# Kernel tuning notes

Hardware: AMD Instinct MI355X
Metric: run time of the kernel (lower is better)

## Reference

```python
"""Hybrid streaming-encoder trunk: 4 layers of a Griffin-style parallel-branch block.

Each layer:
  h  = RMSNorm(x)
  z  = h @ W_in + b_in     (single combined projection; columns partitioned among
                            mLSTM q/k/v/o/i/f, retention q/k/v/g, and two branch gates)
  branch A: mLSTM matrix memory (4 heads, dk=dv=256), exponential input gate,
            sigmoid forget gate, running-max stabiliser, chunkwise-parallel form;
            q/k pass a causal depthwise conv (width 4) + swish; output = o * headnorm(h)
  branch B: multi-scale retention (4 heads, dk=256, dv=512), per-head decay
            gamma_h = 1 - 2^(-5-h), rotary on q/k, chunkwise-recurrent form;
            output = swish(g) * headnorm(retention)
  merge:    y = sig(gate_A) * (A @ W_bA) + sig(gate_B) * (B @ W_bB);  x += y @ W_out
  channel:  x += relu(RMSNorm(x) @ W1 + b1)^2 @ W2 + b2
  per-layer embedding: x += sigmoid(RMSNorm(x) @ W_pg) * (p[i] @ W_pe)
Final RMSNorm.

Inputs: x (BATCH, SEQ, D_MODEL), p (DEPTH, BATCH, SEQ, 256), per-layer weights stacked
along a leading DEPTH axis. Output: (BATCH, SEQ, D_MODEL).
Both recurrences run forward in time, so every frame reads only itself and earlier frames,
which satisfies the chunk-causal constraint (no frame ever reads a later chunk).
"""
import jax, jax.numpy as jnp
from jax import lax

D_MODEL = 1024
BATCH = 4
SEQ = 8192
DEPTH = 4

CHUNK = 64
PE_DIM = 256
EPS = 1e-6
M_HEADS = 4
M_DK = 256
M_DV = 256
M_QK = M_HEADS * M_DK
M_V = M_HEADS * M_DV
CONV_K = 4
R_HEADS = 4
R_DK = 256
R_DV = 512
R_QK = R_HEADS * R_DK
R_V = R_HEADS * R_DV
ROPE_BASE = 10000.0
D_FF = 4 * D_MODEL
IN_SIZES = (M_QK, M_QK, M_V, M_V, M_HEADS, M_HEADS, R_QK, R_QK, R_V, R_V, D_MODEL, D_MODEL)
N_IN = M_QK * 2 + M_V * 2 + M_HEADS * 2 + R_QK * 2 + R_V * 2 + D_MODEL * 2
F_GATE_OFFSET = M_QK * 2 + M_V * 2 + M_HEADS


def split_cols(z):
    outs = []
    off = 0
    for s in IN_SIZES:
        outs.append(z[..., off:off + s])
        off += s
    return outs


def rmsnorm(x, g):
    xf = x.astype(jnp.float32)
    y = xf * lax.rsqrt(jnp.mean(xf * xf, axis=-1, keepdims=True) + EPS)
    return (y * g.astype(jnp.float32)).astype(x.dtype)


def head_layernorm(y, g, n_heads):
    B, S, W = y.shape
    yf = y.astype(jnp.float32).reshape(B, S, n_heads, W // n_heads)
    mu = jnp.mean(yf, axis=-1, keepdims=True)
    var = jnp.mean(jnp.square(yf - mu), axis=-1, keepdims=True)
    yn = ((yf - mu) * lax.rsqrt(var + EPS)).reshape(B, S, W)
    return yn * g.astype(jnp.float32)


def causal_conv(u, w, b):
    S = u.shape[1]
    up = jnp.pad(u, ((0, 0), (CONV_K - 1, 0), (0, 0)))
    out = b
    for j in range(CONV_K):
        out = out + up[:, j:j + S, :] * w[j]
    return out


def rope(x, cos, sin):
    half = x.shape[-1] // 2
    x1, x2 = x[..., :half], x[..., half:]
    return jnp.concatenate([x1 * cos - x2 * sin, x1 * sin + x2 * cos], axis=-1)


def to_chunks(x, n_heads):
    B, S, W = x.shape
    return x.reshape(B, S // CHUNK, CHUNK, n_heads, W // n_heads).transpose(1, 0, 3, 2, 4)


def gates_to_chunks(g):
    B, S, H = g.shape
    return g.reshape(B, S // CHUNK, CHUNK, H).transpose(1, 0, 3, 2)


def from_chunks(y):
    NC, B, H, L, d = y.shape
    return y.transpose(1, 0, 3, 2, 4).reshape(B, NC * L, H * d)


def mlstm_chunkwise(q, k, v, li, lf):
    """Stabilised mLSTM. q,k: (NC,B,H,L,dk); v: (NC,B,H,L,dv); li: log input gate
    (pre-activation of exp gate), lf: log sigmoid forget gate, both (NC,B,H,L).
    State (C, n, m) with true memory = exp(m) * C."""
    NC, B, H, L, dk = q.shape
    dv = v.shape[-1]
    causal = jnp.tril(jnp.ones((L, L), dtype=bool))

    def step(carry, inp):
        C, n, m = carry
        qc, kc, vc, lic, lfc = inp
        b = jnp.cumsum(lfc, axis=-1)
        log_intra = b[..., :, None] - b[..., None, :] + lic[..., None, :]
        log_intra = jnp.where(causal, log_intra, -jnp.inf)
        log_inter = b + m[..., None]
        m_t = jnp.maximum(log_inter, jnp.max(log_intra, axis=-1))
        d_intra = jnp.exp(log_intra - m_t[..., None])
        d_inter = jnp.exp(log_inter - m_t)
        s = jnp.einsum('bhtd,bhsd->bhts', qc, kc) * d_intra
        num = jnp.einsum('bhts,bhsv->bhtv', s, vc) + d_inter[..., None] * jnp.einsum('bhtd,bhdv->bhtv', qc, C)
        den = jnp.sum(s, axis=-1) + d_inter * jnp.einsum('bhtd,bhd->bht', qc, n)
        h = num / jnp.maximum(jnp.abs(den), jnp.exp(-m_t))[..., None]
        b_end = b[..., -1]
        log_w = b_end[..., None] - b + lic
        m_new = jnp.maximum(b_end + m, jnp.max(log_w, axis=-1))
        w = jnp.exp(log_w - m_new[..., None])
        decay = jnp.exp(b_end + m - m_new)
        C = decay[..., None, None] * C + jnp.einsum('bhsd,bhsv->bhdv', kc * w[..., None], vc)
        n = decay[..., None] * n + jnp.einsum('bhs,bhsd->bhd', w, kc)
        return (C, n, m_new), h

    init = (jnp.zeros((B, H, dk, dv), jnp.float32), jnp.zeros((B, H, dk), jnp.float32),
            jnp.zeros((B, H), jnp.float32))
    _, hs = lax.scan(step, init, (q, k, v, li, lf))
    return hs


def retention_chunkwise(q, k, v, log_gamma):
    """Chunkwise-recurrent retention. q,k: (NC,B,H,L,dk); v: (NC,B,H,L,dv); log_gamma: (H,)."""
    NC, B, H, L, dk = q.shape
    dv = v.shape[-1]
    pos = jnp.arange(L, dtype=jnp.float32)
    diff = pos[:, None] - pos[None, :]
    lg = log_gamma[:, None, None]
    intra = jnp.where(diff >= 0, jnp.exp(jnp.maximum(diff, 0.0) * lg), 0.0)
    inter = jnp.exp((pos + 1.0) * log_gamma[:, None])
    kdec = jnp.exp((L - 1.0 - pos) * log_gamma[:, None])
    cdec = jnp.exp(L * log_gamma)

    def step(R, inp):
        qc, kc, vc = inp
        s = jnp.einsum('bhtd,bhsd->bhts', qc, kc) * intra
        y = jnp.einsum('bhts,bhsv->bhtv', s, vc) + jnp.einsum('bhtd,bhdv->bhtv', qc, R) * inter[..., None]
        R = cdec[:, None, None] * R + jnp.einsum('bhsd,bhsv->bhdv', kc * kdec[..., None], vc)
        return R, y

    _, ys = lax.scan(step, jnp.zeros((B, H, dk, dv), jnp.float32), (q, k, v))
    return ys


def setup_inputs(seed: int = 0) -> dict:
    key = jax.random.key(seed)
    ks = jax.random.split(key, 24)
    f32 = jnp.float32

    def nrm(k, shape, scale):
        return jax.random.normal(k, shape, f32) * scale

    def gain(k, shape):
        return 1.0 + 0.05 * jax.random.normal(k, shape, f32)

    b_in = nrm(ks[4], (DEPTH, N_IN), 0.02)
    f_bias = jnp.linspace(3.0, 6.0, M_HEADS, dtype=f32)[None, :] + nrm(ks[5], (DEPTH, M_HEADS), 0.1)
    b_in = b_in.at[:, F_GATE_OFFSET:F_GATE_OFFSET + M_HEADS].set(f_bias)
    return {
        "x": nrm(ks[0], (BATCH, SEQ, D_MODEL), 1.0),
        "p": nrm(ks[1], (DEPTH, BATCH, SEQ, PE_DIM), 1.0),
        "norm1_g": gain(ks[2], (DEPTH, D_MODEL)),
        "w_in": nrm(ks[3], (DEPTH, D_MODEL, N_IN), D_MODEL ** -0.5),
        "b_in": b_in,
        "conv_w": nrm(ks[6], (DEPTH, CONV_K, 2 * M_QK), CONV_K ** -0.5),
        "conv_b": nrm(ks[7], (DEPTH, 2 * M_QK), 0.02),
        "m_norm_g": gain(ks[8], (DEPTH, M_V)),
        "r_norm_g": gain(ks[9], (DEPTH, R_V)),
        "w_bm": nrm(ks[10], (DEPTH, M_V, D_MODEL), M_V ** -0.5),
        "w_br": nrm(ks[11], (DEPTH, R_V, D_MODEL), R_V ** -0.5),
        "w_out": nrm(ks[12], (DEPTH, D_MODEL, D_MODEL), D_MODEL ** -0.5),
        "norm2_g": gain(ks[13], (DEPTH, D_MODEL)),
        "w_ff1": nrm(ks[14], (DEPTH, D_MODEL, D_FF), D_MODEL ** -0.5),
        "b_ff1": nrm(ks[15], (DEPTH, D_FF), 0.02),
        "w_ff2": nrm(ks[16], (DEPTH, D_FF, D_MODEL), D_FF ** -0.5),
        "b_ff2": nrm(ks[17], (DEPTH, D_MODEL), 0.02),
        "norm3_g": gain(ks[18], (DEPTH, D_MODEL)),
        "w_pe_gate": nrm(ks[19], (DEPTH, D_MODEL, D_MODEL), D_MODEL ** -0.5),
        "w_pe": nrm(ks[20], (DEPTH, PE_DIM, D_MODEL), PE_DIM ** -0.5),
        "final_g": gain(ks[21], (D_MODEL,)),
    }


def reference(x, p, norm1_g, w_in, b_in, conv_w, conv_b, m_norm_g, r_norm_g, w_bm, w_br,
              w_out, norm2_g, w_ff1, b_ff1, w_ff2, b_ff2, norm3_g, w_pe_gate, w_pe, final_g):
    B, S, _ = x.shape
    dt = x.dtype
    f32 = jnp.float32
    pos = jnp.arange(S, dtype=f32)
    inv_freq = ROPE_BASE ** (-jnp.arange(0, R_DK, 2, dtype=f32) / R_DK)
    ang = pos[:, None] * inv_freq[None, :]
    cos = jnp.cos(ang)[:, None, :]
    sin = jnp.sin(ang)[:, None, :]
    log_gamma = jnp.log(1.0 - jnp.exp2(-5.0 - jnp.arange(R_HEADS, dtype=f32)))

    for i in range(DEPTH):
        h = rmsnorm(x, norm1_g[i])
        z = h @ w_in[i] + b_in[i]
        _, _, mv, mo, mi, mf, rq, rk, rv, rg, gm, gr = split_cols(z)
        qk = jax.nn.silu(causal_conv(z[..., :2 * M_QK], conv_w[i], conv_b[i]))
        mq = qk[..., :M_QK] * (M_DK ** -0.5)
        mk = qk[..., M_QK:]

        hm = mlstm_chunkwise(
            to_chunks(mq.astype(f32), M_HEADS), to_chunks(mk.astype(f32), M_HEADS),
            to_chunks(mv.astype(f32), M_HEADS),
            gates_to_chunks(mi.astype(f32)), gates_to_chunks(jax.nn.log_sigmoid(mf.astype(f32))))
        hm = from_chunks(hm)
        y_m = (jax.nn.sigmoid(mo.astype(f32)) * head_layernorm(hm, m_norm_g[i], M_HEADS)).astype(dt)

        rq4 = rope(rq.astype(f32).reshape(B, S, R_HEADS, R_DK), cos, sin)
        rk4 = rope(rk.astype(f32).reshape(B, S, R_HEADS, R_DK), cos, sin) * (R_DK ** -0.5)
        hr = retention_chunkwise(
            to_chunks(rq4.reshape(B, S, R_QK), R_HEADS), to_chunks(rk4.reshape(B, S, R_QK), R_HEADS),
            to_chunks(rv.astype(f32), R_HEADS), log_gamma)
        hr = from_chunks(hr)
        y_r = (jax.nn.silu(rg.astype(f32)) * head_layernorm(hr, r_norm_g[i], R_HEADS)).astype(dt)

        merged = jax.nn.sigmoid(gm) * (y_m @ w_bm[i]) + jax.nn.sigmoid(gr) * (y_r @ w_br[i])
        x = x + merged @ w_out[i]

        h2 = rmsnorm(x, norm2_g[i])
        x = x + jnp.square(jax.nn.relu(h2 @ w_ff1[i] + b_ff1[i])) @ w_ff2[i] + b_ff2[i]

        h3 = rmsnorm(x, norm3_g[i])
        x = x + jax.nn.sigmoid(h3 @ w_pe_gate[i]) * (p[i] @ w_pe[i])

    return rmsnorm(x, final_g)
```

## Files before the change

### kernel.hip

```cpp
#include <hip/hip_runtime.h>
#include <hip/hip_cooperative_groups.h>
#include <cstdio>
#include <cstdint>
namespace cg = cooperative_groups;

#define LAS __attribute__((address_space(3)))
typedef unsigned short bf16_t;
typedef short bf16x8 __attribute__((ext_vector_type(8)));
typedef short s16x4 __attribute__((ext_vector_type(4)));
typedef float f32x4 __attribute__((ext_vector_type(4)));
typedef float f32x2 __attribute__((ext_vector_type(2)));
typedef unsigned u32x4 __attribute__((ext_vector_type(4)));
typedef unsigned u32x2 __attribute__((ext_vector_type(2)));

constexpr int XL_OFF = 131072, XL_SZ = 1280;
constexpr int NTOK = 32768, DM = 1024, SEQ = 8192, NLAYER = 4, NIN = 12296, ZW = 7168, FF = 4096, PED = 256;
constexpr float EPS = 1e-6f;
constexpr size_t MiB = 1u << 20;
constexpr size_t WS_W1 = 0, WS_WY = 15 * MiB, WS_WGM = 21 * MiB, WS_WGR = 23 * MiB, WS_WBM = 25 * MiB, WS_WBR = 27 * MiB, WS_WOUT = 31 * MiB,
                 WS_WFF1 = 33 * MiB, WS_WFF2 = 41 * MiB, WS_WPG = 49 * MiB, WS_WPE = 51 * MiB, WS_PB = 52 * MiB, WS_XB0 = 68 * MiB, WS_XB1 = 132 * MiB,
                 WS_MG = 196 * MiB, WS_GATES = 260 * MiB, WS_SS0 = 261 * MiB, WS_SS1 = 263 * MiB, WS_HSTAT = 265 * MiB, WS_ROPE = 281 * MiB, WS_Z = 289 * MiB,
                 WS_GV = 737 * MiB, WS_CTL = 739 * MiB, WS_WY1 = 740 * MiB, WS_WGM1 = 746 * MiB, WS_WGR1 = 748 * MiB, WS_END = 750 * MiB;
constexpr int LDS_BYTES = 155648;

struct Params {
    const float *x, *p, *norm1_g, *w_in, *b_in, *conv_w, *conv_b, *m_norm_g, *r_norm_g, *w_bm, *w_br, *w_out, *norm2_g, *w_ff1, *b_ff1, *w_ff2, *b_ff2,
        *norm3_g, *w_pe_gate, *w_pe, *final_g;
    float* out; unsigned char* ws;
};

__device__ __forceinline__ int lane_id_fresh() { unsigned z = 0u; asm volatile("" : "+v"(z)); return (int)__builtin_amdgcn_mbcnt_hi(~0u, __builtin_amdgcn_mbcnt_lo(~0u, z)); }
__device__ __forceinline__ unsigned cvt_pk_bf16(float lo, float hi) { unsigned r; asm volatile("v_cvt_pk_bf16_f32 %0, %1, %2" : "=v"(r) : "v"(lo), "v"(hi)); return r; }
__device__ __forceinline__ float bflo(unsigned u) { return __uint_as_float(u << 16); }
__device__ __forceinline__ float bfhi(unsigned u) { return __uint_as_float(u & 0xffff0000u); }
__device__ __forceinline__ float sigmoidf_(float v) { return 1.f / (1.f + __expf(-v)); }
__device__ __forceinline__ f32x4 sigmoid4(f32x4 v) { return (f32x4){sigmoidf_(v[0]), sigmoidf_(v[1]), sigmoidf_(v[2]), sigmoidf_(v[3])}; }
__device__ __forceinline__ u32x2 pack4(f32x4 v) { u32x2 w; w.x = cvt_pk_bf16(v[0], v[1]); w.y = cvt_pk_bf16(v[2], v[3]); return w; }
__device__ __forceinline__ u32x4 pack8(f32x4 a, f32x4 b) { u32x4 w; w.x = cvt_pk_bf16(a[0], a[1]); w.y = cvt_pk_bf16(a[2], a[3]); w.z = cvt_pk_bf16(b[0], b[1]); w.w = cvt_pk_bf16(b[2], b[3]); return w; }
#define LDS_WAIT() asm volatile("s_waitcnt lgkmcnt(0)" ::: "memory")

constexpr int BM = 256, BK = 64, HALF = 128, HTB = HALF * BK * 2, STAGE_BYTES = 8 * HTB, NXCD = 8, WGM = 8;
__device__ __forceinline__ int lds_byte(int r, int c) { const int st = (r >> 4) * 2 + (c >> 5), rr = r & 15, cc = c & 31, ob = rr * 64 + cc * 2; return st * 1024 + (ob ^ (((ob >> 9) & 1) << 5)); }
__device__ __forceinline__ int perm32(int rho) { const int n = rho >> 4, i = rho & 15; return 8 * (i >> 2) + 4 * n + (i & 3); }
__device__ __forceinline__ void stage_rc(int b, int& R, int& C) { const int st = b / 1024, sb = b % 1024, swz = sb ^ (((sb >> 9) & 1) << 5); R = (st >> 1) * 16 + swz / 64; C = (st & 1) * 32 + (swz % 64) / 2; }

struct UnitD { const char* A; const char* B; unsigned lda, ldb; int nt, pm, pn, sub; };
struct SubG { const char* A; const char* B; unsigned lda, ldb; int nt; };
struct TileOrder {
    int nM, nN, nwg, G, c;
    __device__ void init(int M, int N, int G_, int c_) { nM = M / BM; nN = N / BM; nwg = nM * nN; G = G_; c = c_; }
    __device__ bool tile(int i, int& pm, int& pn) const {
        const long L = (long)i * G + c; if (L >= nwg) return false;
        int wgid = (int)L; { const int q = nwg / NXCD, r = nwg % NXCD, xcd = wgid % NXCD, off = wgid / NXCD; wgid = (xcd < r ? xcd * (q + 1) : r * (q + 1) + (xcd - r) * q) + off; }
        const int nig = WGM * nN, gid = wgid / nig, fm = gid * WGM, gsz = (nM - fm) < WGM ? (nM - fm) : WGM;
        pm = fm + ((wgid % nig) % gsz); pn = (wgid % nig) / gsz; return true;
    }
};
template <int NSUB> struct Sched {
// ... 60 lines not shown
    for (;;) {
        const bool has_next = S.next(ui + 1, nxt);
        const char* nA = has_next ? nxt.A : cA; const char* nB = has_next ? nxt.B : cB;
        const unsigned nlda = has_next ? nxt.lda : cur.lda, nldb = has_next ? nxt.ldb : cur.ldb;
        const size_t hA = (size_t)HALF * cur.lda, hB = (size_t)HALF * cur.ldb, nhA = (size_t)HALF * nlda, nhB = (size_t)HALF * nldb;
        const int nt = cur.nt;
        for (int t = 0; t < nt; t += 2) {
            const bool last = (t == nt - 2);
            const char* a1 = cA + (size_t)(t + 1) * kstep;
            const char* a2 = last ? nA : cA + (size_t)(t + 2) * kstep; const char* b2 = last ? nB : cB + (size_t)(t + 2) * kstep;
            const char* a3 = a2 + kstep; const char* b3 = b2 + kstep;
            const unsigned la2 = last ? nlda : cur.lda, lb2 = last ? nldb : cur.ldb;
            const size_t ha2 = last ? nhA : hA, hb2 = last ? nhB : hB;
            PG8_LDB(B0, 0, 0); PG8_LDB(B1, 0, 1); PG8_SCHED; PG8_LDA(At, 0, 0); PG8_STAGE(PG8_SA(1, 1), a1 + hA, cur.lda);
            PG8_WAIT_VX(); PG8_WAIT_L(0); PG8_BAR; PG8_MMA(0, 0, At, B0); PG8_MMA(0, 1, At, B1); PG8_BAR; PG8_SCHED;
            PG8_LDA(At, 0, 1); PG8_STAGEB(PG8_SB(0, 0), b2, lb2); PG8_STAGEB(PG8_SB(0, 1), b2 + hb2, lb2); PG8_STAGE(PG8_SA(0, 0), a2, la2);
            PG8_WAIT_VX(); PG8_WAIT_L(0); PG8_BAR; PG8_MMA(1, 0, At, B0); PG8_MMA(1, 1, At, B1); PG8_BAR; PG8_SCHED;
            PG8_LDB(B0, 1, 0); PG8_LDB(B1, 1, 1); PG8_SCHED; PG8_LDA(At, 1, 0); PG8_STAGE(PG8_SA(0, 1), a2 + ha2, la2);
            PG8_WAIT_VX(); PG8_WAIT_L(0); PG8_BAR; PG8_MMA(0, 0, At, B0); PG8_MMA(0, 1, At, B1); PG8_BAR; PG8_SCHED;
            PG8_LDA(At, 1, 1); PG8_STAGEB(PG8_SB(1, 0), b3, lb2); PG8_STAGEB(PG8_SB(1, 1), b3 + hb2, lb2); PG8_STAGE(PG8_SA(1, 0), a3, la2);
            PG8_WAIT_V(8); PG8_WAIT_L(0); PG8_BAR; PG8_MMA(1, 0, At, B0); PG8_MMA(1, 1, At, B1); PG8_BAR; PG8_SCHED;
        }
        if (wr == 0) PG8_BAR;
        (void)E(acc, cur, wr, wc, fr, fq, xl + (ui & 1) * XL_SZ);
        if (has_next) E.pre(nxt, PRE_TID(), xl + ((ui + 1) & 1) * XL_SZ);
        if (!has_next) break;
#pragma unroll
        for (int a = 0; a < 2; ++a)
#pragma unroll
            for (int b = 0; b < 2; ++b)
#pragma unroll
                for (int m = 0; m < 4; ++m)
#pragma unroll
                    for (int n = 0; n < 2; ++n) acc[a][b][m][n] = (f32x4){0.f, 0.f, 0.f, 0.f};
        cur = nxt; cA = nA; cB = nB; ++ui;
        if (wr == 1) PG8_BAR;
    }
    PG8_WAIT_V(0);
    PG8_BAR;
#undef PG8_SA
#undef PG8_SB
#undef PG8_STAGE
#undef PG8_STAGEB
#undef PG8_STAGE_
#undef PG8_LDA
#undef PG8_LDB
// ... 39 lines not shown

__device__ __forceinline__ void unpack8(const u32x4 w, f32x4& a, f32x4& b) { a = (f32x4){bflo(w.x), bfhi(w.x), bflo(w.y), bfhi(w.y)}; b = (f32x4){bflo(w.z), bfhi(w.z), bflo(w.w), bfhi(w.w)}; }
template <bool BIAS, bool GATED>
__device__ __forceinline__ int x_update(const AccT& acc, const UnitD& u, int wr, int wc, int fr, int fq, const bf16_t* xin, bf16_t* xout, float* ss, const float* bias, const bf16_t* gate) {
    f32x4 bv[2][2];
    FOR_BJ FOR_N bv[bj][n] = BIAS ? *(const f32x4*)(bias + COL(bj, n)) : (f32x4){0.f, 0.f, 0.f, 0.f};
    FOR_AI {
#pragma unroll
      for (int mh = 0; mh < 2; ++mh) {
        u32x4 xv[4][2], gv[4][2];
#pragma unroll
        for (int m = mh * 2; m < mh * 2 + 2; ++m) FOR_BJ {
            const size_t o = (size_t)ROW(ai, m) * DM + COL(bj, 0);
            xv[m][bj] = *(const u32x4*)(xin + o);
            if (GATED) gv[m][bj] = *(const u32x4*)(gate + o);
        }
#pragma unroll
        for (int m = mh * 2; m < mh * 2 + 2; ++m) {
            const int row = ROW(ai, m);
            float part = 0.f;
            FOR_BJ {
                f32x4 x0, x1; unpack8(xv[m][bj], x0, x1);
                f32x4 a0 = acc[ai][bj][m][0], a1 = acc[ai][bj][m][1];
                if (GATED) { f32x4 g0, g1; unpack8(gv[m][bj], g0, g1); a0 = a0 * g0; a1 = a1 * g1; }
                if (BIAS) { a0 = a0 + bv[bj][0]; a1 = a1 + bv[bj][1]; }
                const f32x4 r0 = x0 + a0, r1 = x1 + a1;
                part += ((r0[0] * r0[0] + r0[1] * r0[1]) + (r0[2] * r0[2] + r0[3] * r0[3])) + ((r1[0] * r1[0] + r1[1] * r1[1]) + (r1[2] * r1[2] + r1[3] * r1[3]));
                *(u32x4*)(xout + (size_t)row * DM + COL(bj, 0)) = pack8(r0, r1);
            }
            part += __shfl_xor(part, 16); part += __shfl_xor(part, 32);
            if (fq == 0) ss[(size_t)row * 16 + u.pn * 4 + wc] = part;
        }
        asm volatile("" ::: "memory");
      }
    }
    return 16;
}

struct EpiIn {
    const float* ss; const float* bin; bf16_t* Z; float* gates; const float* ropec;
    __device__ __forceinline__ void pre(const UnitD& nu, int tid, LAS float* xb) const {
        pre_rstd(ss, nu, tid, xb);
        if (tid < 64) { const int c = tid * 4, col = nu.pn * BM + c;
            const f32x4 b = (nu.pn < 28) ? *(const f32x4*)(bin + (col < 3072 ? col : col + 1032)) : (c < 8 ? *(const f32x4*)(bin + 4096 + c) : (f32x4){0.f, 0.f, 0.f, 0.f});
            *(LAS f32x4*)(xb + 768 + c) = b; }
    }
    __device__ __forceinline__ int operator()(const AccT& acc, const UnitD& u, int wr, int wc, int fr, int fq, const LAS float* xb) const {
        f32x4 bv[2][2];
        FOR_BJ FOR_N bv[bj][n] = XB_BI(bj, n);
        float rs[2][4];
        FOR_AI FOR_M rs[ai][m] = XB_RS(ai, m);
        if (u.pn < 28) {
            if (u.pn >= 12 && u.pn < 20) {
                const float sc = u.pn >= 16 ? 0.0625f : 1.f;
                const float* ropes = ropec + (size_t)SEQ * 128;
                FOR_AI {
#pragma unroll
                    for (int mh = 0; mh < 2; ++mh) {
                        f32x4 cv[2][2], sv[2][2];
#pragma unroll
                        for (int mm = 0; mm < 2; ++mm) FOR_N { const size_t o = (size_t)(ROW(ai, mh * 2 + mm) & (SEQ - 1)) * 128 + wc * 32 + fq * 8 + n * 4; cv[mm][n] = *(const f32x4*)(ropec + o); sv[mm][n] = *(const f32x4*)(ropes + o); }
#pragma unroll
                        for (int mm = 0; mm < 2; ++mm) {
                            const int m = mh * 2 + mm;
                            f32x4 o1[2], o2[2];
                            FOR_N {
                                const f32x4 x1 = acc[ai][0][m][n] * rs[ai][m] + bv[0][n], x2 = acc[ai][1][m][n] * rs[ai][m] + bv[1][n];
                                o1[n] = (x1 * cv[mm][n] - x2 * sv[mm][n]) * sc; o2[n] = (x1 * sv[mm][n] + x2 * cv[mm][n]) * sc;
                            }
                            bf16_t* zr = Z + (size_t)ROW(ai, m) * ZW;
                            *(u32x4*)(zr + COL(0, 0)) = pack8(o1[0], o1[1]);
                            *(u32x4*)(zr + COL(1, 0)) = pack8(o2[0], o2[1]);
                        }
                        asm volatile("" ::: "memory");
                    }
                }
            } else {
                FOR_AI FOR_M FOR_BJ *(u32x4*)(Z + (size_t)ROW(ai, m) * ZW + COL(bj, 0)) = pack8(acc[ai][bj][m][0] * rs[ai][m] + bv[bj][0], acc[ai][bj][m][1] * rs[ai][m] + bv[bj][1]);
            }
            return 16;
        } else {
            const f32x4 b0 = bv[0][0], b1 = bv[0][1];
            if (wc == 0 && fq == 0) { FOR_AI FOR_M { float* gp = gates + (size_t)ROW(ai, m) * 8; *(f32x4*)gp = acc[ai][0][m][0] * rs[ai][m] + b0; *(f32x4*)(gp + 4) = acc[ai][0][m][1] * rs[ai][m] + b1; } }
            return 0;
        }
    }
};
struct EpiY {
    const float* ss; const float* bin; bf16_t* Z; const float* hstat; const float* mg; const float* rg;
    __device__ __forceinline__ void pre(const UnitD& nu, int tid, LAS float* xb) const {
        pre_rstd(ss, nu, tid, xb);
        const bool isM = nu.pn < 4; const int hidx = isM ? nu.pn : 4 + ((nu.pn - 4) >> 1);
        const float invw = __builtin_bit_cast(float, __builtin_amdgcn_readfirstlane(isM ? 0x3b800000 : 0x3b000000));
        const float* hp = hstat + ((size_t)(nu.pm * BM + (tid >> 1)) * 8 + hidx) * 16 + (tid & 1) * 8;
        f32x4 t = (f32x4){0.f, 0.f, 0.f, 0.f};
        if (!(isM && (tid & 1))) t = *(const f32x4*)hp + *(const f32x4*)(hp + 4);
        float sm = t[0] + t[2], q = t[1] + t[3];
        sm += __shfl_xor(sm, 1); q += __shfl_xor(q, 1);
        if ((tid & 1) == 0) { const float mu = sm * invw; xb[256 + (tid >> 1)] = mu; xb[512 + (tid >> 1)] = rsqrtf(fmaxf(q * invw - mu * mu, 0.f) + EPS); }
        pre_vec(bin + (isM ? 3072 : 7176) + nu.pn * BM, tid, xb + 768);
        pre_vec((isM ? mg : rg - 1024) + nu.pn * BM, tid, xb + 1024);
    }
    __device__ __forceinline__ int operator()(const AccT& acc, const UnitD& u, int wr, int wc, int fr, int fq, const LAS float* xb) const {
        const bool isM = u.pn < 4;
        FOR_AI {
            float rs[4], mu[4], hr[4];
            FOR_M { rs[m] = XB_RS(ai, m); mu[m] = XB_MU(ai, m); hr[m] = XB_HR(ai, m); }
            FOR_M {
                u32x4 hv[2];
                FOR_BJ { const int col = COL(bj, 0); hv[bj] = *(const u32x4*)(Z + (size_t)ROW(ai, m) * ZW + (isM ? 2048 + col : col + 4096)); }
                FOR_BJ {
                    const int col = COL(bj, 0);
                    const u32x4 w = hv[bj];
                    f32x4 hh[2];
                    FOR_N {
                        const f32x4 g = acc[ai][bj][m][n] * rs[m] + XB_BI(bj, n);
                        f32x4 gate = sigmoid4(g);
                        if (!isM) gate = gate * g;
                        const unsigned w0 = n ? w.z : w.x, w1 = n ? w.w : w.y;
                        const f32x4 h = (f32x4){bflo(w0), bfhi(w0), bflo(w1), bfhi(w1)};
                        hh[n] = (h - mu[m]) * hr[m] * XB_GN(bj, n) * gate;
                    }
                    *(u32x4*)(Z + (size_t)ROW(ai, m) * ZW + (isM ? 2048 + col : col + 4096)) = pack8(hh[0], hh[1]);
                }
                asm volatile("" ::: "memory");
            }
        }
        return 16;
    }
};
struct EpiMerge {
    const float* ss; const float* bin; bf16_t* Z; bf16_t* MG; int sub0;
    __device__ __forceinline__ void pre(const UnitD& nu, int tid, LAS float* xb) const {
        const int sub = nu.sub + sub0;
        if (sub == 0 || sub == 2) { pre_rstd(ss, nu, tid, xb); pre_vec(bin + (sub == 0 ? 10248 : 11272) + nu.pn * BM, tid, xb + 768); }
    }
    __device__ __forceinline__ int operator()(const AccT& acc, const UnitD& u, int wr, int wc, int fr, int fq, const LAS float* xb) const {
        const int sub = u.sub + sub0;
        if (sub == 0 || sub == 2) {
            const int toff = (sub == 0) ? 0 : 1024;
            f32x4 bv[2][2];
            FOR_BJ FOR_N bv[bj][n] = XB_BI(bj, n);
            float rs[2][4];
            FOR_AI FOR_M rs[ai][m] = XB_RS(ai, m);
            FOR_AI FOR_M FOR_BJ *(u32x4*)(Z + (size_t)ROW(ai, m) * ZW + toff + COL(bj, 0)) = pack8(sigmoid4(acc[ai][bj][m][0] * rs[ai][m] + bv[bj][0]), sigmoid4(acc[ai][bj][m][1] * rs[ai][m] + bv[bj][1]));
        } else if (sub == 1) {
            FOR_AI {
#pragma unroll
                for (int mh = 0; mh < 2; ++mh) {
                    u32x4 tv[2][2];
#pragma unroll
                    for (int mm = 0; mm < 2; ++mm) FOR_BJ tv[mm][bj] = *(const u32x4*)(Z + (size_t)ROW(ai, mh * 2 + mm) * ZW + COL(bj, 0));
#pragma unroll
                    for (int mm = 0; mm < 2; ++mm) FOR_BJ { const int m = mh * 2 + mm; f32x4 t0, t1; unpack8(tv[mm][bj], t0, t1); *(u32x4*)(Z + (size_t)ROW(ai, m) * ZW + COL(bj, 0)) = pack8(t0 * acc[ai][bj][m][0], t1 * acc[ai][bj][m][1]); }
                    asm volatile("" ::: "memory");
                }
            }
        } else {
            FOR_AI {
#pragma unroll
                for (int mh = 0; mh < 2; ++mh) {
                    u32x4 ta[2][2], tb[2][2];
#pragma unroll
                    for (int mm = 0; mm < 2; ++mm) FOR_BJ { const bf16_t* zr = Z + (size_t)ROW(ai, mh * 2 + mm) * ZW + COL(bj, 0); ta[mm][bj] = *(const u32x4*)zr; tb[mm][bj] = *(const u32x4*)(zr + 1024); }
#pragma unroll
                    for (int mm = 0; mm < 2; ++mm) FOR_BJ {
                        const int m = mh * 2 + mm;
                        f32x4 a0, a1, b0, b1; unpack8(ta[mm][bj], a0, a1); unpack8(tb[mm][bj], b0, b1);
                        *(u32x4*)(MG + (size_t)ROW(ai, m) * DM + COL(bj, 0)) = pack8(a0 + b0 * acc[ai][bj][m][0], a1 + b1 * acc[ai][bj][m][1]);
                    }
                    asm volatile("" ::: "memory");
                }
            }
        }
        return 16;
    }
};
struct EpiX {
    const bf16_t* xin; bf16_t* xout; float* ss; const float* bias;
    __device__ __forceinline__ void pre(const UnitD&, int, LAS float*) const {}
    __device__ __forceinline__ int operator()(const AccT& acc, const UnitD& u, int wr, int wc, int fr, int fq, const LAS float* xb) const {
        if (bias) return x_update<true, false>(acc, u, wr, wc, fr, fq, xin, xout, ss, bias, nullptr);
        return x_update<false, false>(acc, u, wr, wc, fr, fq, xin, xout, ss, nullptr, nullptr);
    }
};
struct EpiFF1 {
    const float* ss; const float* b1; bf16_t* H;
    __device__ __forceinline__ void pre(const UnitD& nu, int tid, LAS float* xb) const { pre_rstd(ss, nu, tid, xb); pre_vec(b1 + nu.pn * BM, tid, xb + 768); }
    __device__ __forceinline__ int operator()(const AccT& acc, const UnitD& u, int wr, int wc, int fr, int fq, const LAS float* xb) const {
        f32x4 bv[2][2];
        FOR_BJ FOR_N bv[bj][n] = XB_BI(bj, n);
        float rs[2][4];
        FOR_AI FOR_M rs[ai][m] = XB_RS(ai, m);
        FOR_AI FOR_M FOR_BJ {
            f32x4 vv[2];
            FOR_N {
                f32x4 v = acc[ai][bj][m][n] * rs[ai][m] + bv[bj][n];
                v = (f32x4){fmaxf(v[0], 0.f), fmaxf(v[1], 0.f), fmaxf(v[2], 0.f), fmaxf(v[3], 0.f)};
                vv[n] = v * v;
            }
            *(u32x4*)(H + (size_t)ROW(ai, m) * FF + COL(bj, 0)) = pack8(vv[0], vv[1]);
        }
        return 16;
    }
};
struct EpiPE {
    const float* ssr; bf16_t* T; const bf16_t* xin; bf16_t* xout; float* ssw;
    __device__ __forceinline__ void pre(const UnitD& nu, int tid, LAS float* xb) const { if (nu.sub == 0) pre_rstd(ssr, nu, tid, xb); }
    __device__ __forceinline__ int operator()(const AccT& acc, const UnitD& u, int wr, int wc, int fr, int fq, const LAS float* xb) const {
        if (u.sub == 0) {
            float rs[2][4];
            FOR_AI FOR_M rs[ai][m] = XB_RS(ai, m);
            FOR_AI FOR_M FOR_BJ *(u32x4*)(T + (size_t)ROW(ai, m) * DM + COL(bj, 0)) = pack8(sigmoid4(acc[ai][bj][m][0] * rs[ai][m]), sigmoid4(acc[ai][bj][m][1] * rs[ai][m]));
            return 16;
        }
        return x_update<false, true>(acc, u, wr, wc, fr, fq, xin, xout, ssw, nullptr, T);
    }
};

__device__ __forceinline__ void tr_item(const float* W, int ldw, int col0, const float* gs, int K, bf16_t* WT, int nrow0, LAS float* scr, int kb, int lane, int nvalid) {
    const int k0 = 64 * kb;
#pragma unroll 8
    for (int i = 0; i < 32; ++i) {
        const int kk = 2 * i + (lane >> 5), n = lane & 31;
        float v = (n < nvalid) ? W[(size_t)(k0 + kk) * ldw + col0 + n] : 0.f;
        if (gs) v *= gs[k0 + kk];
        scr[kk * 33 + n] = v;
    }
    LDS_WAIT(); asm volatile("" ::: "memory");
    const int c = lane & 7;
#pragma unroll
    for (int j = 0; j < 4; ++j) {
        const int n = (lane >> 3) + 8 * j; const LAS float* s = scr + (8 * c) * 33 + n;
        u32x4 o; o.x = cvt_pk_bf16(s[0 * 33], s[1 * 33]); o.y = cvt_pk_bf16(s[2 * 33], s[3 * 33]); o.z = cvt_pk_bf16(s[4 * 33], s[5 * 33]); o.w = cvt_pk_bf16(s[6 * 33], s[7 * 33]);
        *(u32x4*)(WT + (size_t)(nrow0 + n) * K + k0 + 8 * c) = o;
    }
// ... 65 lines not shown
            for (int o = 1; o < 64; o <<= 1) s += __shfl_xor(s, o);
            if (lane < 16) ss[(size_t)row * 16 + lane] = (lane == 0) ? s : 0.f;
        }
        float* rc = (float*)(ws + WS_ROPE); float* rsn = rc + (size_t)SEQ * 128;
        for (int i = (vcu * 512 + tid); i < SEQ * 128; i += G * 512) {
            const int pos = i >> 7, j = i & 127;
            const double invf = exp2(-(double)j * (13.287712379549449 / 128.0));
            double ang = (double)pos * invf;
            const double k = rint(ang * 0.15915494309189535);
            ang = ang - k * 6.283185307179586;
            const float af = (float)ang;
            rc[i] = cosf(af); rsn[i] = sinf(af);
        }
    }
}

constexpr int QP = 544, VP = 144, VRP = 208, OBP = 336;
constexpr int S_Q = 0, S_K = 34816, S_ST = 69632, S_VT = 113152, S_VW = 126464, S_P = 139776, S_VEC = 148992;
static_assert(S_K == 64 * QP && S_ST == 2 * 64 * QP && S_VT == S_ST + 80 * QP && S_VW == S_VT + 64 * VRP && S_P == S_VW + 64 * VRP && S_VEC == S_P + 64 * VP && S_VEC + 1024 <= LDS_BYTES - 64, "scan LDS map");
__device__ __forceinline__ s16x4 tr_read(const LAS unsigned char* p) {
    typedef short v4i16_t __attribute__((ext_vector_type(4)));
    return __builtin_bit_cast(s16x4, __builtin_amdgcn_ds_read_tr16_b64_v4i16((LAS v4i16_t*)p));
}

#define MFMA16(a, b, c) __builtin_amdgcn_mfma_f32_16x16x32_bf16((a), (b), (c), 0, 0, 0)
__device__ __forceinline__ void prescan_phase(const Params& P, int l, bf16_t* QC, bf16_t* KC, const bf16_t* XB, const float* ss, LAS unsigned char* lds, int vcu, int G, const int tid) {
    const int lane = tid & 63, wave = __builtin_amdgcn_readfirstlane(tid >> 6);
    bf16_t* Z = (bf16_t*)(P.ws + WS_Z);
    const int gt = vcu * 512 + tid, NT = G * 512;
    for (int it = gt; it < (NTOK / 4) * 256; it += NT) {
        const int cc = it & 255, tgp = it >> 8, ch = cc * 8, mat = ch >> 10, rowb = 4 * tgp, pos0 = rowb & (SEQ - 1);
        const float* cw = P.conv_w + (size_t)l * 8192 + ch; const float* cb = P.conv_b + (size_t)l * 2048 + ch;
        u32x4 raw[7];
#pragma unroll
        for (int i = 0; i < 7; ++i) {
            raw[i] = (u32x4){0u, 0u, 0u, 0u};
            if (pos0 - 3 + i >= 0) raw[i] = *(const u32x4*)(Z + (size_t)(rowb - 3 + i) * ZW + ch);
        }
        f32x4 wv[4][2], bb[2];
#pragma unroll
        for (int j = 0; j < 4; ++j) { wv[j][0] = *(const f32x4*)(cw + j * 2048); wv[j][1] = *(const f32x4*)(cw + j * 2048 + 4); }
        bb[0] = *(const f32x4*)cb; bb[1] = *(const f32x4*)(cb + 4);
        bf16_t* dst = (mat ? KC : QC) + (size_t)rowb * 1024 + (ch & 1023);
        const float sc = mat ? 1.f : 0.0625f;
#pragma unroll
        for (int tt = 0; tt < 4; ++tt) {
            f32x4 o0 = bb[0], o1 = bb[1];
#pragma unroll
            for (int j = 0; j < 4; ++j) {
                const u32x4 rw = raw[tt + j];
                o0 = o0 + wv[j][0] * (f32x4){bflo(rw.x), bfhi(rw.x), bflo(rw.y), bfhi(rw.y)};
                o1 = o1 + wv[j][1] * (f32x4){bflo(rw.z), bfhi(rw.z), bflo(rw.w), bfhi(rw.w)};
            }
            o0 = o0 * sigmoid4(o0) * sc; o1 = o1 * sigmoid4(o1) * sc;
            u32x4 pk; pk.x = cvt_pk_bf16(o0[0], o0[1]); pk.y = cvt_pk_bf16(o0[2], o0[3]); pk.z = cvt_pk_bf16(o1[0], o1[1]); pk.w = cvt_pk_bf16(o1[2], o1[3]);
            *(u32x4*)(dst + (size_t)tt * 1024) = pk;
        }
    }
    {
        const int r = lane & 15, q = lane >> 4;
        const bf16_t* Wg = (const bf16_t*)(P.ws + WS_W1) + (size_t)7168 * DM;
        const float* bin = P.b_in + (size_t)l * NIN;
        LAS float* gsc = (LAS float*)lds;
        f32x4* GV = (f32x4*)(P.ws + WS_GV);
        for (int blk = vcu; blk < NTOK / 128; blk += G) {
            const int rowt = blk * 128 + wave * 16 + r;
            f32x4 acc = (f32x4){0.f, 0.f, 0.f, 0.f};
            const bf16_t* wp = Wg + (size_t)r * DM + q * 8; const bf16_t* xp = XB + (size_t)rowt * DM + q * 8;
#pragma unroll 16
            for (int kk = 0; kk < 32; ++kk) acc = MFMA16(*(const bf16x8*)(wp + kk * 32), *(const bf16x8*)(xp + kk * 32), acc);
            const f32x4 bv = (q < 2) ? *(const f32x4*)(bin + 4096 + 4 * q) : (f32x4){0.f, 0.f, 0.f, 0.f};
            const f32x4 pv = *(const f32x4*)(ss + (size_t)rowt * 16 + q * 4);
            float sq = (pv[0] + pv[1]) + (pv[2] + pv[3]);
            sq += __shfl_xor(sq, 16); sq += __shfl_xor(sq, 32);
            const float rs = rsqrtf(sq * (1.f / DM) + EPS);
            if (q < 2) {
#pragma unroll
                for (int j = 0; j < 4; ++j) gsc[(4 * q + j) * 128 + wave * 16 + r] = acc[j] * rs + bv[j];
            }
            __syncthreads();
            {
                const int c = wave >> 2, h = wave & 3;
                const float li = gsc[h * 128 + c * 64 + lane], mf = gsc[(4 + h) * 128 + c * 64 + lane];
                const float lf = fminf(mf, 0.f) - log1pf(expf(-fabsf(mf)));
                float bcs = lf;
#pragma unroll
                for (int o = 1; o < 64; o <<= 1) { const float v = __shfl_up(bcs, o); if (lane >= o) bcs += v; }
                const float a = li - bcs;
                float pm = a;
#pragma unroll
                for (int o = 1; o < 64; o <<= 1) { const float v = __shfl_up(pm, o); if (lane >= o) pm = fmaxf(pm, v); }
                GV[(size_t)(blk * 128 + c * 64 + lane) * 4 + h] = (f32x4){a, pm, bcs, 0.f};
            }
            __syncthreads();
        }
    }
}

__device__ __forceinline__ void scan_phase(const Params& P, int l, const bf16_t* QC, const bf16_t* KC, LAS unsigned char* lds, int vcu, const int tid) {
    if (vcu >= 192) return;
    const int lane = tid & 63, wid = __builtin_amdgcn_readfirstlane(tid >> 6), r = lane & 15, q = lane >> 4;
    const bool isM = vcu < 64;
    int bh, slice; if (isM) { bh = vcu >> 2; slice = vcu & 3; } else { const int t = vcu - 64; bh = t >> 3; slice = t & 7; }
    const int b = bh >> 2, h = bh & 3;
    const int vcol = isM ? 2048 + h * 256 + slice * 64 : 5120 + h * 512 + slice * 64;
    const int hidx = isM ? h : 4 + h;
    bf16_t* Z = (bf16_t*)(P.ws + WS_Z);
    const f32x4* GV = (const f32x4*)(P.ws + WS_GV);
    float* hstat = (float*)(P.ws + WS_HSTAT);
    const bf16_t* qsrc = isM ? QC + (size_t)b * SEQ * 1024 + h * 256 : Z + (size_t)b * SEQ * ZW + 3072 + h * 256;
    const bf16_t* ksrc = isM ? KC + (size_t)b * SEQ * 1024 + h * 256 : Z + (size_t)b * SEQ * ZW + 4096 + h * 256;
    const size_t qkp = isM ? 1024 : ZW;
    LAS unsigned char* SQ = lds + S_Q; LAS unsigned char* SK = lds + S_K; LAS unsigned char* SST = lds + S_ST; LAS unsigned char* SVT = lds + S_VT;
    LAS unsigned char* SVW = lds + S_VW; LAS unsigned char* SP = lds + S_P; LAS unsigned char* OB = lds + S_Q;
    LAS float* vecU = (LAS float*)(lds + S_VEC); LAS float* vecA = vecU + 64; LAS float* vecDI = vecU + 128; LAS float* vecEN = vecU + 192;
    { unsigned zz = 0u; asm volatile("" : "+v"(zz)); const u32x4 z4 = (u32x4){zz, zz, zz, zz};
      for (int i = tid; i < (S_P - S_ST) / 16; i += 512) *(LAS u32x4*)(SST + i * 16) = z4; }
    __syncthreads();
// ... 236 lines not shown
    bf16_t* WGRc = (bf16_t*)(ws + ((lq & 1) ? WS_WGR1 : WS_WGR)); bf16_t* WGRn = (bf16_t*)(ws + ((lq & 1) ? WS_WGR : WS_WGR1)); \
    (void)Z; (void)MG; (void)gates; (void)hstat; (void)XBc; (void)XBn; (void)ssc; (void)ssn; (void)bin; (void)WYc; (void)WYn; (void)WGMc; (void)WGMn; (void)WGRc; (void)WGRn
#define OPQ() int tq = wave * 64 + lane_id_fresh(), vcuq = vcu, Gq = G; asm volatile("" : "+s"(vcuq), "+s"(Gq))
__global__ void __launch_bounds__(512, 2) fwd_megakernel(Params P) {
    extern __shared__ __attribute__((aligned(16))) unsigned char lds_raw[];
    LAS unsigned char* lds = (LAS unsigned char*)lds_raw;
    cg::grid_group grid = cg::this_grid();
    const int G = gridDim.x, bx = blockIdx.x;
    const int vcu = (G % 8 == 0) ? (bx % 8) * (G / 8) + bx / 8 : bx;
    const int wave = __builtin_amdgcn_readfirstlane((int)threadIdx.x >> 6);
    unsigned* barw = (unsigned*)(P.ws + WS_CTL);
    volatile LAS unsigned* bst = (volatile LAS unsigned*)(lds + LDS_BYTES - 64);
    { const int tid0 = threadIdx.x; if (bx == 0) for (int i = tid0; i < XCD_BAR_WORDS; i += 512) barw[i] = 0u;
      if (tid0 < 2) bst[tid0] = 0u; }
    XcdBarrier xbar; xbar.bar = barw; xbar.x = 0; xbar.st = bst;
    bool posted = false;
#define LANEID() ((int)__builtin_amdgcn_mbcnt_hi(~0u, __builtin_amdgcn_mbcnt_lo(~0u, 0u)))
#define GSYNC() do { const bool t0_ = (wave == 0) && (lane_id_fresh() == 0); if (!posted) { grid.sync(); xbar = xcd_barrier_post(barw, bst, t0_); posted = true; } else xcd_barrier(xbar, t0_); } while (0)
    { OPQ(); prep0_phase(P, vcuq, Gq, tq); }
    for (int l = 0; l < NLAYER; ++l) {
        if (l == 0) { { LQ(); OPQ(); prep_phase(P, 0, 0, WYc, WGMc, WGRc, lds, vcuq * 8, Gq * 8, tq); } GSYNC(); }
        if (PH(1)) {
            LQ();
            Sched<1> S; S.T.init(NTOK, 7168, G, bx);
            S.g0 = SubG{(const char*)XBc, (const char*)(ws + WS_W1), 2048u, 2048u, 16}; S.g1 = S.g0; S.g2 = S.g0; S.g3 = S.g0;
            EpiIn E{ssc, bin, Z, gates, (const float*)(ws + WS_ROPE)};
            { OPQ(); gemm_phase(lds, S, E, tq); }
        }
        GSYNC();
        if (PH(2)) { LQ(); OPQ(); prescan_phase(P, lq, MG, XBn, XBc, ssc, lds, vcuq, Gq, tq); pconv_phase(P, lq, vcuq * 8, Gq * 8, tq); }
        GSYNC();
        if (PH(2)) { LQ(); OPQ(); scan_phase(P, lq, MG, XBn, lds, vcuq, tq); }
        if (vcu >= 192) {   LQ();
            { OPQ(); prep_phase(P, lq, 1, WYn, WGMn, WGRn, lds, (vcuq - 192) * 8, 512, tq); }
            if (lq + 1 < NLAYER) { OPQ(); prep_phase(P, lq + 1, 0, WYn, WGMn, WGRn, lds, (vcuq - 192) * 8, 512, tq); }
            __syncthreads();
            Sched<1> S; S.T.init(NTOK, 1024, 64, vcu - 192);
            S.g0 = SubG{(const char*)XBc, (const char*)WGMc, 2048u, 2048u, 16}; S.g1 = S.g0; S.g2 = S.g0; S.g3 = S.g0;
            EpiMerge E{ssc, bin, Z, MG, 0};
            { OPQ(); gemm_phase(lds, S, E, tq); }
        }
        GSYNC();
        if (PH(3)) {
            LQ();
            Sched<1> S; S.T.init(NTOK, 3072, G, bx);
            S.g0 = SubG{(const char*)XBc, (const char*)WYc, 2048u, 2048u, 16}; S.g1 = S.g0; S.g2 = S.g0; S.g3 = S.g0;
            EpiY E{ssc, bin, Z, hstat, P.m_norm_g + lq * 1024, P.r_norm_g + lq * 2048};
            { OPQ(); gemm_phase(lds, S, E, tq); }
        }
        GSYNC();
        if (PH(4)) {
            LQ();
            Sched<3> S; S.T.init(NTOK, 1024, G, bx);
// ... 89 lines not shown
```

Measured before the change: 10.26 ms.

## Fold gate projection into input GEMM and hand-schedule epilogue FMAs

Widens the input-projection GEMM from 7168 to 7424 columns so the mLSTM input/forget gate logits come out of the main GEMM epilogue. Prescan then reads precomputed gates instead of running its own small per-block MFMA projection with LDS staging and block syncs. The GEMM epilogues are also rewritten with inline-asm FMA/mul/add helpers, and sigmoid now uses a fast reciprocal. This adds an extra column tile to the big GEMM, plus hard s_nop padding before each epilogue, and the asm volatile helpers block compiler scheduling.

```diff
diff --git a/kernel.hip b/kernel.hip
--- a/kernel.hip
+++ b/kernel.hip
@@ -33,7 +33,19 @@
 __device__ __forceinline__ unsigned cvt_pk_bf16(float lo, float hi) { unsigned r; asm volatile("v_cvt_pk_bf16_f32 %0, %1, %2" : "=v"(r) : "v"(lo), "v"(hi)); return r; }
 __device__ __forceinline__ float bflo(unsigned u) { return __uint_as_float(u << 16); }
 __device__ __forceinline__ float bfhi(unsigned u) { return __uint_as_float(u & 0xffff0000u); }
-__device__ __forceinline__ float sigmoidf_(float v) { return 1.f / (1.f + __expf(-v)); }
+__device__ __forceinline__ float fma_s(float a, float b, float c) { float r; asm volatile("v_fma_f32 %0, %1, %2, %3" : "=v"(r) : "v"(a), "v"(b), "v"(c)); return r; }
+__device__ __forceinline__ float mul_s(float a, float b) { float r; asm volatile("v_mul_f32_e32 %0, %1, %2" : "=v"(r) : "v"(a), "v"(b)); return r; }
+__device__ __forceinline__ float add_s(float a, float b) { float r; asm volatile("v_add_f32_e32 %0, %1, %2" : "=v"(r) : "v"(a), "v"(b)); return r; }
+__device__ __forceinline__ float sub_s(float a, float b) { float r; asm volatile("v_sub_f32_e32 %0, %1, %2" : "=v"(r) : "v"(a), "v"(b)); return r; }
+__device__ __forceinline__ float relu_s(float a) { float r; asm volatile("v_max_f32_e32 %0, 0, %1" : "=v"(r) : "v"(a)); return r; }
+__device__ __forceinline__ f32x4 fma4s(f32x4 a, float s, f32x4 c) { return (f32x4){fma_s(a[0], s, c[0]), fma_s(a[1], s, c[1]), fma_s(a[2], s, c[2]), fma_s(a[3], s, c[3])}; }
+__device__ __forceinline__ f32x4 fma4(f32x4 a, f32x4 b, f32x4 c) { return (f32x4){fma_s(a[0], b[0], c[0]), fma_s(a[1], b[1], c[1]), fma_s(a[2], b[2], c[2]), fma_s(a[3], b[3], c[3])}; }
+__device__ __forceinline__ f32x4 mul4(f32x4 a, f32x4 b) { return (f32x4){mul_s(a[0], b[0]), mul_s(a[1], b[1]), mul_s(a[2], b[2]), mul_s(a[3], b[3])}; }
+__device__ __forceinline__ f32x4 mul4s(f32x4 a, float s) { return (f32x4){mul_s(a[0], s), mul_s(a[1], s), mul_s(a[2], s), mul_s(a[3], s)}; }
+__device__ __forceinline__ f32x4 add4(f32x4 a, f32x4 b) { return (f32x4){add_s(a[0], b[0]), add_s(a[1], b[1]), add_s(a[2], b[2]), add_s(a[3], b[3])}; }
+__device__ __forceinline__ f32x4 sub4s(f32x4 a, float s) { return (f32x4){sub_s(a[0], s), sub_s(a[1], s), sub_s(a[2], s), sub_s(a[3], s)}; }
+__device__ __forceinline__ f32x4 relu4(f32x4 a) { return (f32x4){relu_s(a[0]), relu_s(a[1]), relu_s(a[2]), relu_s(a[3])}; }
+__device__ __forceinline__ float sigmoidf_(float v) { float r = __builtin_amdgcn_rcpf(1.f + __expf(-v)); asm volatile("s_nop 1" : "+v"(r)); return r; }
 __device__ __forceinline__ f32x4 sigmoid4(f32x4 v) { return (f32x4){sigmoidf_(v[0]), sigmoidf_(v[1]), sigmoidf_(v[2]), sigmoidf_(v[3])}; }
 __device__ __forceinline__ u32x2 pack4(f32x4 v) { u32x2 w; w.x = cvt_pk_bf16(v[0], v[1]); w.y = cvt_pk_bf16(v[2], v[3]); return w; }
 __device__ __forceinline__ u32x4 pack8(f32x4 a, f32x4 b) { u32x4 w; w.x = cvt_pk_bf16(a[0], a[1]); w.y = cvt_pk_bf16(a[2], a[3]); w.z = cvt_pk_bf16(b[0], b[1]); w.w = cvt_pk_bf16(b[2], b[3]); return w; }
@@ -140,6 +152,7 @@
             PG8_WAIT_V(8); PG8_WAIT_L(0); PG8_BAR; PG8_MMA(1, 0, At, B0); PG8_MMA(1, 1, At, B1); PG8_BAR; PG8_SCHED;
         }
         if (wr == 0) PG8_BAR;
+        asm volatile("s_nop 15\n\ts_nop 7" ::: "memory");
         (void)E(acc, cur, wr, wc, fr, fq, xl + (ui & 1) * XL_SZ);
         if (has_next) E.pre(nxt, PRE_TID(), xl + ((ui + 1) & 1) * XL_SZ);
         if (!has_next) break;
@@ -225,10 +238,12 @@
             FOR_BJ {
                 f32x4 x0, x1; unpack8(xv[m][bj], x0, x1);
                 f32x4 a0 = acc[ai][bj][m][0], a1 = acc[ai][bj][m][1];
-                if (GATED) { f32x4 g0, g1; unpack8(gv[m][bj], g0, g1); a0 = a0 * g0; a1 = a1 * g1; }
-                if (BIAS) { a0 = a0 + bv[bj][0]; a1 = a1 + bv[bj][1]; }
-                const f32x4 r0 = x0 + a0, r1 = x1 + a1;
-                part += ((r0[0] * r0[0] + r0[1] * r0[1]) + (r0[2] * r0[2] + r0[3] * r0[3])) + ((r1[0] * r1[0] + r1[1] * r1[1]) + (r1[2] * r1[2] + r1[3] * r1[3]));
+                f32x4 r0, r1;
+                if (GATED) { f32x4 g0, g1; unpack8(gv[m][bj], g0, g1); r0 = fma4(a0, g0, x0); r1 = fma4(a1, g1, x1); }
+                else { r0 = add4(x0, a0); r1 = add4(x1, a1); }
+                if (BIAS) { r0 = add4(r0, bv[bj][0]); r1 = add4(r1, bv[bj][1]); }
+#pragma unroll
+                for (int e = 0; e < 4; ++e) { part = fma_s(r0[e], r0[e], part); part = fma_s(r1[e], r1[e], part); }
                 *(u32x4*)(xout + (size_t)row * DM + COL(bj, 0)) = pack8(r0, r1);
             }
             part += __shfl_xor(part, 16); part += __shfl_xor(part, 32);
@@ -268,8 +283,9 @@
                             const int m = mh * 2 + mm;
                             f32x4 o1[2], o2[2];
                             FOR_N {
-                                const f32x4 x1 = acc[ai][0][m][n] * rs[ai][m] + bv[0][n], x2 = acc[ai][1][m][n] * rs[ai][m] + bv[1][n];
-                                o1[n] = (x1 * cv[mm][n] - x2 * sv[mm][n]) * sc; o2[n] = (x1 * sv[mm][n] + x2 * cv[mm][n]) * sc;
+                                const f32x4 x1 = mul4s(fma4s(acc[ai][0][m][n], rs[ai][m], bv[0][n]), sc), x2 = mul4s(fma4s(acc[ai][1][m][n], rs[ai][m], bv[1][n]), sc);
+#pragma unroll
+                                for (int e = 0; e < 4; ++e) { o1[n][e] = fma_s(x1[e], cv[mm][n][e], -mul_s(x2[e], sv[mm][n][e])); o2[n][e] = fma_s(x1[e], sv[mm][n][e], mul_s(x2[e], cv[mm][n][e])); }
                             }
                             bf16_t* zr = Z + (size_t)ROW(ai, m) * ZW;
                             *(u32x4*)(zr + COL(0, 0)) = pack8(o1[0], o1[1]);
@@ -279,12 +295,12 @@
                     }
                 }
             } else {
-                FOR_AI FOR_M FOR_BJ *(u32x4*)(Z + (size_t)ROW(ai, m) * ZW + COL(bj, 0)) = pack8(acc[ai][bj][m][0] * rs[ai][m] + bv[bj][0], acc[ai][bj][m][1] * rs[ai][m] + bv[bj][1]);
+                FOR_AI FOR_M FOR_BJ *(u32x4*)(Z + (size_t)ROW(ai, m) * ZW + COL(bj, 0)) = pack8(fma4s(acc[ai][bj][m][0], rs[ai][m], bv[bj][0]), fma4s(acc[ai][bj][m][1], rs[ai][m], bv[bj][1]));
             }
             return 16;
         } else {
             const f32x4 b0 = bv[0][0], b1 = bv[0][1];
-            if (wc == 0 && fq == 0) { FOR_AI FOR_M { float* gp = gates + (size_t)ROW(ai, m) * 8; *(f32x4*)gp = acc[ai][0][m][0] * rs[ai][m] + b0; *(f32x4*)(gp + 4) = acc[ai][0][m][1] * rs[ai][m] + b1; } }
+            if (wc == 0 && fq == 0) { FOR_AI FOR_M { float* gp = gates + (size_t)ROW(ai, m) * 8; *(f32x4*)gp = fma4s(acc[ai][0][m][0], rs[ai][m], b0); *(f32x4*)(gp + 4) = fma4s(acc[ai][0][m][1], rs[ai][m], b1); } }
             return 0;
         }
     }
@@ -317,12 +333,12 @@
                     const u32x4 w = hv[bj];
                     f32x4 hh[2];
                     FOR_N {
-                        const f32x4 g = acc[ai][bj][m][n] * rs[m] + XB_BI(bj, n);
+                        const f32x4 g = fma4s(acc[ai][bj][m][n], rs[m], XB_BI(bj, n));
                         f32x4 gate = sigmoid4(g);
-                        if (!isM) gate = gate * g;
+                        if (!isM) gate = mul4(gate, g);
                         const unsigned w0 = n ? w.z : w.x, w1 = n ? w.w : w.y;
                         const f32x4 h = (f32x4){bflo(w0), bfhi(w0), bflo(w1), bfhi(w1)};
-                        hh[n] = (h - mu[m]) * hr[m] * XB_GN(bj, n) * gate;
+                        hh[n] = mul4(mul4(mul4s(sub4s(h, mu[m]), hr[m]), XB_GN(bj, n)), gate);
                     }
                     *(u32x4*)(Z + (size_t)ROW(ai, m) * ZW + (isM ? 2048 + col : col + 4096)) = pack8(hh[0], hh[1]);
                 }
@@ -346,7 +362,7 @@
             FOR_BJ FOR_N bv[bj][n] = XB_BI(bj, n);
             float rs[2][4];
             FOR_AI FOR_M rs[ai][m] = XB_RS(ai, m);
-            FOR_AI FOR_M FOR_BJ *(u32x4*)(Z + (size_t)ROW(ai, m) * ZW + toff + COL(bj, 0)) = pack8(sigmoid4(acc[ai][bj][m][0] * rs[ai][m] + bv[bj][0]), sigmoid4(acc[ai][bj][m][1] * rs[ai][m] + bv[bj][1]));
+            FOR_AI FOR_M FOR_BJ *(u32x4*)(Z + (size_t)ROW(ai, m) * ZW + toff + COL(bj, 0)) = pack8(sigmoid4(fma4s(acc[ai][bj][m][0], rs[ai][m], bv[bj][0])), sigmoid4(fma4s(acc[ai][bj][m][1], rs[ai][m], bv[bj][1])));
         } else if (sub == 1) {
             FOR_AI {
 #pragma unroll
@@ -355,7 +371,7 @@
 #pragma unroll
                     for (int mm = 0; mm < 2; ++mm) FOR_BJ tv[mm][bj] = *(const u32x4*)(Z + (size_t)ROW(ai, mh * 2 + mm) * ZW + COL(bj, 0));
 #pragma unroll
-                    for (int mm = 0; mm < 2; ++mm) FOR_BJ { const int m = mh * 2 + mm; f32x4 t0, t1; unpack8(tv[mm][bj], t0, t1); *(u32x4*)(Z + (size_t)ROW(ai, m) * ZW + COL(bj, 0)) = pack8(t0 * acc[ai][bj][m][0], t1 * acc[ai][bj][m][1]); }
+                    for (int mm = 0; mm < 2; ++mm) FOR_BJ { const int m = mh * 2 + mm; f32x4 t0, t1; unpack8(tv[mm][bj], t0, t1); *(u32x4*)(Z + (size_t)ROW(ai, m) * ZW + COL(bj, 0)) = pack8(mul4(t0, acc[ai][bj][m][0]), mul4(t1, acc[ai][bj][m][1])); }
                     asm volatile("" ::: "memory");
                 }
             }
@@ -370,7 +386,7 @@
                     for (int mm = 0; mm < 2; ++mm) FOR_BJ {
                         const int m = mh * 2 + mm;
                         f32x4 a0, a1, b0, b1; unpack8(ta[mm][bj], a0, a1); unpack8(tb[mm][bj], b0, b1);
-                        *(u32x4*)(MG + (size_t)ROW(ai, m) * DM + COL(bj, 0)) = pack8(a0 + b0 * acc[ai][bj][m][0], a1 + b1 * acc[ai][bj][m][1]);
+                        *(u32x4*)(MG + (size_t)ROW(ai, m) * DM + COL(bj, 0)) = pack8(fma4(b0, acc[ai][bj][m][0], a0), fma4(b1, acc[ai][bj][m][1], a1));
                     }
                     asm volatile("" ::: "memory");
                 }
@@ -398,9 +414,8 @@
         FOR_AI FOR_M FOR_BJ {
             f32x4 vv[2];
             FOR_N {
-                f32x4 v = acc[ai][bj][m][n] * rs[ai][m] + bv[bj][n];
-                v = (f32x4){fmaxf(v[0], 0.f), fmaxf(v[1], 0.f), fmaxf(v[2], 0.f), fmaxf(v[3], 0.f)};
-                vv[n] = v * v;
+                const f32x4 v = relu4(fma4s(acc[ai][bj][m][n], rs[ai][m], bv[bj][n]));
+                vv[n] = mul4(v, v);
             }
             *(u32x4*)(H + (size_t)ROW(ai, m) * FF + COL(bj, 0)) = pack8(vv[0], vv[1]);
         }
@@ -414,7 +429,7 @@
         if (u.sub == 0) {
             float rs[2][4];
             FOR_AI FOR_M rs[ai][m] = XB_RS(ai, m);
-            FOR_AI FOR_M FOR_BJ *(u32x4*)(T + (size_t)ROW(ai, m) * DM + COL(bj, 0)) = pack8(sigmoid4(acc[ai][bj][m][0] * rs[ai][m]), sigmoid4(acc[ai][bj][m][1] * rs[ai][m]));
+            FOR_AI FOR_M FOR_BJ *(u32x4*)(T + (size_t)ROW(ai, m) * DM + COL(bj, 0)) = pack8(sigmoid4(mul4s(acc[ai][bj][m][0], rs[ai][m])), sigmoid4(mul4s(acc[ai][bj][m][1], rs[ai][m])));
             return 16;
         }
         return x_update<false, true>(acc, u, wr, wc, fr, fq, xin, xout, ssw, nullptr, T);
@@ -526,9 +541,9 @@
     typedef short v4i16_t __attribute__((ext_vector_type(4)));
     return __builtin_bit_cast(s16x4, __builtin_amdgcn_ds_read_tr16_b64_v4i16((LAS v4i16_t*)p));
 }
-
 #define MFMA16(a, b, c) __builtin_amdgcn_mfma_f32_16x16x32_bf16((a), (b), (c), 0, 0, 0)
-__device__ __forceinline__ void prescan_phase(const Params& P, int l, bf16_t* QC, bf16_t* KC, const bf16_t* XB, const float* ss, LAS unsigned char* lds, int vcu, int G, const int tid) {
+
+__device__ __forceinline__ void prescan_phase(const Params& P, int l, bf16_t* QC, bf16_t* KC, int vcu, int G, const int tid) {
     const int lane = tid & 63, wave = __builtin_amdgcn_readfirstlane(tid >> 6);
     bf16_t* Z = (bf16_t*)(P.ws + WS_Z);
     const int gt = vcu * 512 + tid, NT = G * 512;
@@ -561,43 +576,19 @@
             *(u32x4*)(dst + (size_t)tt * 1024) = pk;
         }
     }
-    {
-        const int r = lane & 15, q = lane >> 4;
-        const bf16_t* Wg = (const bf16_t*)(P.ws + WS_W1) + (size_t)7168 * DM;
-        const float* bin = P.b_in + (size_t)l * NIN;
-        LAS float* gsc = (LAS float*)lds;
-        f32x4* GV = (f32x4*)(P.ws + WS_GV);
-        for (int blk = vcu; blk < NTOK / 128; blk += G) {
-            const int rowt = blk * 128 + wave * 16 + r;
-            f32x4 acc = (f32x4){0.f, 0.f, 0.f, 0.f};
-            const bf16_t* wp = Wg + (size_t)r * DM + q * 8; const bf16_t* xp = XB + (size_t)rowt * DM + q * 8;
-#pragma unroll 16
-            for (int kk = 0; kk < 32; ++kk) acc = MFMA16(*(const bf16x8*)(wp + kk * 32), *(const bf16x8*)(xp + kk * 32), acc);
-            const f32x4 bv = (q < 2) ? *(const f32x4*)(bin + 4096 + 4 * q) : (f32x4){0.f, 0.f, 0.f, 0.f};
-            const f32x4 pv = *(const f32x4*)(ss + (size_t)rowt * 16 + q * 4);
-            float sq = (pv[0] + pv[1]) + (pv[2] + pv[3]);
-            sq += __shfl_xor(sq, 16); sq += __shfl_xor(sq, 32);
-            const float rs = rsqrtf(sq * (1.f / DM) + EPS);
-            if (q < 2) {
-#pragma unroll
-                for (int j = 0; j < 4; ++j) gsc[(4 * q + j) * 128 + wave * 16 + r] = acc[j] * rs + bv[j];
-            }
-            __syncthreads();
-            {
-                const int c = wave >> 2, h = wave & 3;
-                const float li = gsc[h * 128 + c * 64 + lane], mf = gsc[(4 + h) * 128 + c * 64 + lane];
-                const float lf = fminf(mf, 0.f) - log1pf(expf(-fabsf(mf)));
-                float bcs = lf;
-#pragma unroll
-                for (int o = 1; o < 64; o <<= 1) { const float v = __shfl_up(bcs, o); if (lane >= o) bcs += v; }
-                const float a = li - bcs;
-                float pm = a;
-#pragma unroll
-                for (int o = 1; o < 64; o <<= 1) { const float v = __shfl_up(pm, o); if (lane >= o) pm = fmaxf(pm, v); }
-                GV[(size_t)(blk * 128 + c * 64 + lane) * 4 + h] = (f32x4){a, pm, bcs, 0.f};
-            }
-            __syncthreads();
-        }
+    const float* gates = (const float*)(P.ws + WS_GATES); f32x4* GV = (f32x4*)(P.ws + WS_GV);
+    for (int task = vcu * 8 + wave; task < (NTOK / 64) * 4; task += G * 8) {
+        const int h = task & 3, row = (task >> 2) * 64 + lane;
+        const float li = gates[(size_t)row * 8 + h], mf = gates[(size_t)row * 8 + 4 + h];
+        const float lf = fminf(mf, 0.f) - log1pf(expf(-fabsf(mf)));
+        float bcs = lf;
+#pragma unroll
+        for (int o = 1; o < 64; o <<= 1) { const float v = __shfl_up(bcs, o); if (lane >= o) bcs += v; }
+        const float a = li - bcs;
+        float pm = a;
+#pragma unroll
+        for (int o = 1; o < 64; o <<= 1) { const float v = __shfl_up(pm, o); if (lane >= o) pm = fmaxf(pm, v); }
+        GV[(size_t)row * 4 + h] = (f32x4){a, pm, bcs, 0.f};
     }
 }
 
@@ -880,13 +871,13 @@
         if (l == 0) { { LQ(); OPQ(); prep_phase(P, 0, 0, WYc, WGMc, WGRc, lds, vcuq * 8, Gq * 8, tq); } GSYNC(); }
         if (PH(1)) {
             LQ();
-            Sched<1> S; S.T.init(NTOK, 7168, G, bx);
+            Sched<1> S; S.T.init(NTOK, 7424, G, bx);
             S.g0 = SubG{(const char*)XBc, (const char*)(ws + WS_W1), 2048u, 2048u, 16}; S.g1 = S.g0; S.g2 = S.g0; S.g3 = S.g0;
             EpiIn E{ssc, bin, Z, gates, (const float*)(ws + WS_ROPE)};
             { OPQ(); gemm_phase(lds, S, E, tq); }
         }
         GSYNC();
-        if (PH(2)) { LQ(); OPQ(); prescan_phase(P, lq, MG, XBn, XBc, ssc, lds, vcuq, Gq, tq); pconv_phase(P, lq, vcuq * 8, Gq * 8, tq); }
+        if (PH(2)) { LQ(); OPQ(); prescan_phase(P, lq, MG, XBn, vcuq, Gq, tq); pconv_phase(P, lq, vcuq * 8, Gq * 8, tq); }
         GSYNC();
         if (PH(2)) { LQ(); OPQ(); scan_phase(P, lq, MG, XBn, lds, vcuq, tq); }
         if (vcu >= 192) {   LQ();
```

Measured after the change: 10.17 ms. No clear change (-0.9%).
